# Optimization experiments

Measured on AMD Instinct MI355X. Metric: run time of the kernel, lower is better.

## Reference

```python
import math, functools
import jax, jax.numpy as jnp
from jax import lax

D_MODEL = 1024
BATCH = 8
SEQ = 2048
DEPTH = 1
DEC_BATCH = 32
DEC_SEQ = 8
PAST_LEN = 8192
PAGE_SIZE = 128

N_HEADS = 8
N_KV_HEADS = 2
HEAD_DIM = 64
GROUP = N_HEADS // N_KV_HEADS
ATTN_WIDTH = N_HEADS * HEAD_DIM
KV_WIDTH = N_KV_HEADS * HEAD_DIM
ATTN_SCALE = HEAD_DIM ** -0.5
N_IDX_HEADS = 4
IDX_DIM = 64
IDX_SCALE = (IDX_DIM * N_IDX_HEADS) ** -0.5
TOPK_MAX = 256
Q_BLOCK = 128
N_BUCKETS = 32
MAX_DISTANCE = 128
D_CONV = 512
CONV_WIDTH = 3
N_KEYS = 128
N_EXPERTS = N_KEYS * N_KEYS
PEER_HEADS = 8
PEER_KEY_DIM = 128
PEER_HALF = PEER_KEY_DIM // 2
PEER_TOPK_HALF = 16
PEER_TOPK = 16
PEER_BLOCK = 128
DN_ALPHA = (2 * DEPTH) ** 0.25
DN_BETA = (8 * DEPTH) ** -0.25
LN_EPS = 1e-5
MIX_WIDTHS = (ATTN_WIDTH, KV_WIDTH, KV_WIDTH, N_IDX_HEADS * IDX_DIM, N_IDX_HEADS, IDX_DIM,
              D_CONV, D_CONV, D_CONV, D_MODEL, D_MODEL)
D_MIX_IN = sum(MIX_WIDTHS)


def layer_norm(x, g, b):
    xf = x.astype(jnp.float32)
    mu = jnp.mean(xf, axis=-1, keepdims=True)
    var = jnp.mean(jnp.square(xf - mu), axis=-1, keepdims=True)
    return ((xf - mu) * lax.rsqrt(var + LN_EPS)).astype(x.dtype) * g + b


def split_columns(proj):
    parts, start = [], 0
    for w in MIX_WIDTHS:
        parts.append(proj[..., start:start + w])
        start += w
    return parts


def t5_bucket(dist):
    n = jnp.maximum(dist, 0)
    max_exact = N_BUCKETS // 2
    nf = jnp.maximum(n, 1).astype(jnp.float32)
    large = max_exact + (jnp.log(nf / max_exact) / math.log(MAX_DISTANCE / max_exact)
                         * (N_BUCKETS - max_exact)).astype(jnp.int32)
    large = jnp.minimum(large, N_BUCKETS - 1)
    return jnp.where(n < max_exact, n, large)


def indexer_scores(qi, wi, ki, q_pos, k_pos):
    dots = jnp.einsum('bqhd,bld->bqhl', qi, ki).astype(jnp.float32)
    s = jnp.einsum('bqhl,bqh->bql', jax.nn.relu(dots), wi.astype(jnp.float32)) * IDX_SCALE
    mask = k_pos[None, :] <= q_pos[:, None]
    return jnp.where(mask[None], s, -jnp.inf)


def sparse_attend(q, kg, vg, q_pos, sel, rel_bias):
    logits = jnp.einsum('bqgrd,bqkgd->bqgrk', q, kg).astype(jnp.float32) * ATTN_SCALE
    dist = q_pos[None, :, None] - sel
    bias = rel_bias[t5_bucket(dist)]
    bias = bias.reshape(*sel.shape, N_KV_HEADS, GROUP).transpose(0, 1, 3, 4, 2)
    logits = jnp.where((dist >= 0)[:, :, None, None, :], logits + bias.astype(jnp.float32), -jnp.inf)
    p = jax.nn.softmax(logits, axis=-1).astype(vg.dtype)
    o = jnp.einsum('bqgrk,bqkgd->bqgrd', p, vg)
    return o.reshape(o.shape[0], o.shape[1], ATTN_WIDTH)


def attn_prompt(q, k, v, qi, wi, ki, rel_bias):
    B, S = q.shape[0], q.shape[1]
    n_sel = min(TOPK_MAX, S // 4)
    nblk = S // Q_BLOCK
    k_pos = jnp.arange(S)

    def block(args):
        qb, qib, wib, q_pos = args
        scores = indexer_scores(qib, wib, ki, q_pos, k_pos)
        _, sel = lax.top_k(scores, n_sel)
        kg = jax.vmap(lambda kk, ii: kk[ii])(k, sel)
        vg = jax.vmap(lambda vv, ii: vv[ii])(v, sel)
        return sparse_attend(qb, kg, vg, q_pos, sel, rel_bias)

    def to_blocks(a):
        return jnp.swapaxes(a.reshape(B, nblk, Q_BLOCK, *a.shape[2:]), 0, 1)

    pos = jnp.arange(S).reshape(nblk, Q_BLOCK)
    out = lax.map(block, (to_blocks(q), to_blocks(qi), to_blocks(wi), pos))
    return jnp.swapaxes(out, 0, 1).reshape(B, S, ATTN_WIDTH)


def gather_paged(pool, page_table, new_rows, sel):
    B, T, K = sel.shape
    past = page_table.shape[1] * PAGE_SIZE
    is_past = sel < past
    p = jnp.minimum(sel, past - 1)
    phys = jnp.take_along_axis(page_table, (p // PAGE_SIZE).reshape(B, T * K), axis=1).reshape(B, T, K)
    from_past = pool[phys, p % PAGE_SIZE]
    j = jnp.clip(sel - past, 0, new_rows.shape[1] - 1)
    from_new = jax.vmap(lambda n, i: n[i])(new_rows, j)
    return jnp.where(is_past[..., None, None], from_past, from_new)


def attn_sample(q, k_new, v_new, qi, wi, ki_new, cache_k, cache_v, cache_ki, page_table, rel_bias):
    B, T = q.shape[0], q.shape[1]
    past = page_table.shape[1] * PAGE_SIZE
    L = past + T
    n_sel = min(TOPK_MAX, L // 4)
    ki_past = cache_ki[page_table].reshape(B, past, IDX_DIM)
    ki_all = jnp.concatenate([ki_past, ki_new], axis=1)
    q_pos = past + jnp.arange(T)
    scores = indexer_scores(qi, wi, ki_all, q_pos, jnp.arange(L))
    _, sel = lax.top_k(scores, n_sel)
    kg = gather_paged(cache_k, page_table, k_new, sel)
    vg = gather_paged(cache_v, page_table, v_new, sel)
    return sparse_attend(q, kg, vg, q_pos, sel, rel_bias)


def short_conv(bg, cg, xin, prev, conv_w, conv_b):
    u = cg * xin
    up = jnp.concatenate([prev, u], axis=1)
    T = u.shape[1]
    y = conv_b + sum(up[:, j:j + T] * conv_w[j] for j in range(CONV_WIDTH))
    return bg * y, up[:, up.shape[1] - (CONV_WIDTH - 1):]


def peer_ffn(h, wq, k1, k2, u_tab, v_tab):
    lead = h.shape[:-1]
    hf = h.reshape(-1, D_MODEL)
    n = hf.shape[0]
    hf = jnp.pad(hf, ((0, (-n) % PEER_BLOCK), (0, 0)))

    def block(hb):
        q = (hb @ wq).reshape(-1, PEER_HEADS, 2, PEER_HALF)
        s1 = jnp.einsum('nhd,kd->nhk', q[:, :, 0], k1).astype(jnp.float32)
        s2 = jnp.einsum('nhd,kd->nhk', q[:, :, 1], k2).astype(jnp.float32)
        v1, i1 = lax.top_k(s1, PEER_TOPK_HALF)
        v2, i2 = lax.top_k(s2, PEER_TOPK_HALF)
        cand = (v1[..., :, None] + v2[..., None, :]).reshape(*v1.shape[:-1], -1)
        cidx = (i1[..., :, None] * N_KEYS + i2[..., None, :]).reshape(*i1.shape[:-1], -1)
        sv, si = lax.top_k(cand, PEER_TOPK)
        eidx = jnp.take_along_axis(cidx, si, axis=-1)
        g = jax.nn.softmax(sv, axis=-1)
        a = jnp.einsum('nd,nhkd->nhk', hb, u_tab[eidx])
        act = (jax.nn.gelu(a.astype(jnp.float32)) * g).astype(hb.dtype)
        return jnp.einsum('nhk,nhkd->nd', act, v_tab[eidx])

    out = lax.map(block, hf.reshape(-1, PEER_BLOCK, D_MODEL))
    return out.reshape(-1, D_MODEL)[:n].reshape(*lead, D_MODEL)


def decoder_layer(x, c, prev_conv, attn_fn, w_ada, b_ada, w_in, conv_w, conv_b, w_o_attn, w_o_conv,
                  w_out, ln1_g, ln1_b, ln2_g, ln2_b, peer_wq, peer_k1, peer_k2, peer_u, peer_v):
    B, T = x.shape[0], x.shape[1]
    mod = (c @ w_ada + b_ada)[:, None, :]
    sh1, sc1, g1, sh2, sc2, g2 = jnp.split(mod, 6, axis=-1)
    h = x * (1 + sc1) + sh1
    q, k, v, qi, wi, ki, bg, cg, xin, ga, gb = split_columns(h @ w_in)
    q = q.reshape(B, T, N_KV_HEADS, GROUP, HEAD_DIM)
    k = k.reshape(B, T, N_KV_HEADS, HEAD_DIM)
    v = v.reshape(B, T, N_KV_HEADS, HEAD_DIM)
    qi = qi.reshape(B, T, N_IDX_HEADS, IDX_DIM)
    o_attn = attn_fn(q, k, v, qi, wi, ki)
    o_conv, conv_state = short_conv(bg, cg, xin, prev_conv, conv_w, conv_b)
    merged = jax.nn.sigmoid(ga) * (o_attn @ w_o_attn) + jax.nn.sigmoid(gb) * (o_conv @ w_o_conv)
    x = layer_norm(DN_ALPHA * x + g1 * (merged @ w_out), ln1_g, ln1_b)
    h2 = x * (1 + sc2) + sh2
    x = layer_norm(DN_ALPHA * x + g2 * peer_ffn(h2, peer_wq, peer_k1, peer_k2, peer_u, peer_v), ln2_g, ln2_b)
    return x, k, v, ki, conv_state


def setup_inputs(seed: int = 0) -> dict:
    key = jax.random.key(seed)
    ks = jax.random.split(key, 32)
    f32 = jnp.float32

    def nrm(k, shape, s=1.0):
        return jax.random.normal(k, shape, f32) * s

    n_pages = PAST_LEN // PAGE_SIZE
    n_used = DEC_BATCH * n_pages
    n_pool = n_used + max(1, n_used // 4)
    page_table = jax.random.permutation(ks[0], n_pool)[:n_used].reshape(DEC_BATCH, n_pages).astype(jnp.int32)
    return {
        "x_prompt": nrm(ks[1], (BATCH, SEQ, D_MODEL)),
        "x_sample": nrm(ks[2], (DEC_BATCH, DEC_SEQ, D_MODEL)),
        "c_prompt": nrm(ks[3], (BATCH, D_MODEL)),
        "c_sample": nrm(ks[4], (DEC_BATCH, D_MODEL)),
        "cache_k": nrm(ks[5], (DEPTH, n_pool, PAGE_SIZE, N_KV_HEADS, HEAD_DIM)),
        "cache_v": nrm(ks[6], (DEPTH, n_pool, PAGE_SIZE, N_KV_HEADS, HEAD_DIM)),
        "cache_kidx": nrm(ks[7], (DEPTH, n_pool, PAGE_SIZE, IDX_DIM)),
        "state_conv": nrm(ks[8], (DEPTH, DEC_BATCH, CONV_WIDTH - 1, D_CONV)),
        "page_table": page_table,
        "rel_bias": nrm(ks[9], (N_BUCKETS, N_HEADS), 0.5),
        "w_ada": nrm(ks[10], (DEPTH, D_MODEL, 6 * D_MODEL), 0.5 * D_MODEL ** -0.5),
        "b_ada": nrm(ks[11], (DEPTH, 6 * D_MODEL), 0.01),
        "w_in": nrm(ks[12], (DEPTH, D_MODEL, D_MIX_IN), D_MODEL ** -0.5),
        "conv_w": nrm(ks[13], (DEPTH, CONV_WIDTH, D_CONV), CONV_WIDTH ** -0.5),
        "conv_b": nrm(ks[14], (DEPTH, D_CONV), 0.01),
        "w_o_attn": nrm(ks[15], (DEPTH, ATTN_WIDTH, D_MODEL), DN_BETA * ATTN_WIDTH ** -0.5),
        "w_o_conv": nrm(ks[16], (DEPTH, D_CONV, D_MODEL), DN_BETA * D_CONV ** -0.5),
        "w_out": nrm(ks[17], (DEPTH, D_MODEL, D_MODEL), DN_BETA * D_MODEL ** -0.5),
        "ln1_g": 1.0 + nrm(ks[18], (DEPTH, D_MODEL), 0.02),
        "ln1_b": nrm(ks[19], (DEPTH, D_MODEL), 0.02),
        "ln2_g": 1.0 + nrm(ks[20], (DEPTH, D_MODEL), 0.02),
        "ln2_b": nrm(ks[21], (DEPTH, D_MODEL), 0.02),
        "peer_wq": nrm(ks[22], (DEPTH, D_MODEL, PEER_HEADS * PEER_KEY_DIM), D_MODEL ** -0.5),
        "peer_k1": nrm(ks[23], (DEPTH, N_KEYS, PEER_HALF), PEER_HALF ** -0.5),
        "peer_k2": nrm(ks[24], (DEPTH, N_KEYS, PEER_HALF), PEER_HALF ** -0.5),
        "peer_u": nrm(ks[25], (DEPTH, N_EXPERTS, D_MODEL), D_MODEL ** -0.5),
        "peer_v": nrm(ks[26], (DEPTH, N_EXPERTS, D_MODEL), DN_BETA * (PEER_HEADS * PEER_TOPK) ** -0.5),
    }


def reference(x_prompt, x_sample, c_prompt, c_sample, cache_k, cache_v, cache_kidx, state_conv, page_table,
              rel_bias, w_ada, b_ada, w_in, conv_w, conv_b, w_o_attn, w_o_conv, w_out, ln1_g, ln1_b,
              ln2_g, ln2_b, peer_wq, peer_k1, peer_k2, peer_u, peer_v):
    xp, xs = x_prompt, x_sample
    kp_l, vp_l, kip_l, cp_l, ks_l, vs_l, kis_l, cs_l = [], [], [], [], [], [], [], []
    for l in range(DEPTH):
        lw = (w_ada[l], b_ada[l], w_in[l], conv_w[l], conv_b[l], w_o_attn[l], w_o_conv[l], w_out[l],
              ln1_g[l], ln1_b[l], ln2_g[l], ln2_b[l], peer_wq[l], peer_k1[l], peer_k2[l], peer_u[l], peer_v[l])
        prev0 = jnp.zeros((xp.shape[0], CONV_WIDTH - 1, D_CONV), xp.dtype)
        fn_p = functools.partial(attn_prompt, rel_bias=rel_bias)
# ... rest of the reference not shown
```

## Files before the change

kernel.hip:

```cpp
#include <hip/hip_runtime.h>
#include <cstdio>
#include <cstdint>

#ifndef N_LAUNCHES
#define N_LAUNCHES 1
#endif

typedef unsigned short bf16_t;
typedef short bf16x8 __attribute__((ext_vector_type(8)));
typedef float f32x4 __attribute__((ext_vector_type(4)));
typedef float f32x16 __attribute__((ext_vector_type(16)));
typedef unsigned u32x4 __attribute__((ext_vector_type(4)));
typedef unsigned u32x2 __attribute__((ext_vector_type(2)));
#define LAS __attribute__((address_space(3)))

constexpr int D = 1024, NB_P = 8, SEQ = 2048, NB_S = 32, TS = 8, PAST = 8192, PAGE = 128, NPAGES = 64;
constexpr int NTP = NB_P * SEQ;
constexpr int NTS = NB_S * TS;
constexpr int NT = NTP + NTS;
constexpr int NMIX = 4676, NMIXP = 4736;
constexpr int C_Q = 0, C_K = 512, C_V = 640, C_QI = 768, C_KI = 1024, C_BG = 1088, C_CG = 1600, C_XIN = 2112, C_GA = 2624, C_GB = 3648, C_WI = 4672;
constexpr int NSEL = 256;
constexpr float ATTN_SCALE = 0.125f, IDX_SCALE = 0.0625f;
constexpr float DN_ALPHA = 1.189207115002721f, LN_EPS = 1e-5f;
// ... 157 lines not shown
__device__ __forceinline__ int mod_row(int m) { return m < NTP ? (m >> 11) : NB_P + ((m - NTP) >> 3); }

constexpr int P0_MOD_ITEMS = 96;
constexpr int P0_T_WIN = 16 * 74, P0_T_WOA = 8 * 16, P0_T_WOC = 8 * 16, P0_T_WOUT = 16 * 16, P0_T_WQ = 16 * 16;
constexpr int P0_T_ITEMS = P0_T_WIN + P0_T_WOA + P0_T_WOC + P0_T_WOUT + P0_T_WQ;
constexpr int P0_CVT_ITEMS = 2 * (16384 * 1024 / 8192);
constexpr int P0_MISC_ITEMS = 1;
constexpr int P0_ITEMS = P0_MOD_ITEMS + P0_T_ITEMS + P0_CVT_ITEMS + P0_MISC_ITEMS;

__device__ __forceinline__ void p0_mod_item(const Frame& F, int ng) {
    LAS float* cs = (LAS float*)F.lds;
    LAS float* red = (LAS float*)(F.lds + 40 * 256 * 4);
    float acc[40];
#pragma unroll
    for (int r = 0; r < 40; ++r) acc[r] = 0.f;
    const int n = ng * 64 + F.lane;
    for (int kc = 0; kc < 4; ++kc) {
        __syncthreads();
#pragma unroll 1
        for (int hb = 0; hb < 2; ++hb) {
            float cv[10];
#pragma unroll
            for (int i = 0; i < 10; ++i) { const int e = F.tid + (hb * 10 + i) * NTHREADS; const int r = e >> 8, k = e & 255; cv[i] = (r < 8) ? F.c_p[r * D + kc * 256 + k] : F.c_s[(r - 8) * D + kc * 256 + k]; }
#pragma unroll
            for (int i = 0; i < 10; ++i) cs[F.tid + (hb * 10 + i) * NTHREADS] = cv[i];
        }
        __syncthreads();
        float wvv[32];
#pragma unroll
        for (int kk = 0; kk < 32; ++kk) wvv[kk] = F.w_ada[(size_t)(kc * 256 + F.wave * 32 + kk) * 6144 + n];
#pragma unroll
        for (int kk = 0; kk < 32; ++kk) {
            const int kl = F.wave * 32 + kk;
#pragma unroll
            for (int r = 0; r < 40; ++r) acc[r] += cs[r * 256 + kl] * wvv[kk];
        }
    }
#pragma unroll
    for (int r = 0; r < 40; ++r) red[(F.wave * 40 + r) * 64 + F.lane] = acc[r];
    __syncthreads();
    for (int e = F.tid; e < 40 * 64; e += NTHREADS) {
        const int r = e >> 6, l = e & 63; float s = F.b_ada[ng * 64 + l];
#pragma unroll
        for (int w = 0; w < 8; ++w) s += red[(w * 40 + r) * 64 + l];
        F.MOD[r * 6144 + ng * 64 + l] = s;
    }
    __syncthreads();
}
__device__ __forceinline__ void p0_transpose_tile(const Frame& F, const float* W, int N, int K, bf16_t* Wt, int kt, int nt, bool permute) {
    LAS bf16_t* tile = (LAS bf16_t*)F.lds;
    __syncthreads();
    { const int k = F.tid >> 3, c0 = (F.tid & 7) * 8;
      const float* rp = W + (size_t)(kt * 64 + k) * N + nt * 64 + c0;
      const f32x4 z = {0.f, 0.f, 0.f, 0.f};
      const f32x4 v0 = (nt * 64 + c0 < N) ? *(const f32x4*)rp : z, v1 = (nt * 64 + c0 + 4 < N) ? *(const f32x4*)(rp + 4) : z;
#pragma unroll
      for (int j = 0; j < 4; ++j) { tile[k * 66 + c0 + j] = f2bf(v0[j]); tile[k * 66 + c0 + 4 + j] = f2bf(v1[j]); } }
    __syncthreads();
    { const int nl = F.tid >> 3, k0 = (F.tid & 7) * 8; const int n = nt * 64 + nl;
      if (n < N) {
          int nd = n; if (permute) nd = (n < 1024) ? n : (n < 1028 ? C_WI + (n - 1024) : n - 4);
          unsigned p[4];
#pragma unroll
          for (int j = 0; j < 4; ++j) p[j] = (unsigned)tile[(k0 + 2 * j) * 66 + nl] | ((unsigned)tile[(k0 + 2 * j + 1) * 66 + nl] << 16);
          *(u32x4*)(Wt + (size_t)nd * K + kt * 64 + k0) = (u32x4){p[0], p[1], p[2], p[3]};
      } }
}
constexpr int P0_CVT32_ITEMS = 2 * (16384 / 32);
constexpr int P0_OTHER = P0_T_ITEMS + P0_CVT32_ITEMS + 1;
__device__ __forceinline__ void p0_other_item(const Frame& F, int i) {
    if (i < P0_T_ITEMS) {
        if (i < P0_T_WIN) { p0_transpose_tile(F, F.w_in, NMIX, D, F.WIN, i / 74, i % 74, true); return; }
        i -= P0_T_WIN;
        if (i < P0_T_WOA) { p0_transpose_tile(F, F.w_o_attn, D, 512, F.WOA, i / 16, i % 16, false); return; }
        i -= P0_T_WOA;
        if (i < P0_T_WOC) { p0_transpose_tile(F, F.w_o_conv, D, 512, F.WOC, i / 16, i % 16, false); return; }
        i -= P0_T_WOC;
        if (i < P0_T_WOUT) { p0_transpose_tile(F, F.w_out, D, D, F.WOUT, i / 16, i % 16, false); return; }
        i -= P0_T_WOUT;
        p0_transpose_tile(F, F.peer_wq, D, D, F.WQ, i / 16, i % 16, false); return;
    }
    i -= P0_T_ITEMS;
    if (i < P0_CVT32_ITEMS) {
        const float* src = (i < 512) ? F.peer_u : F.peer_v;
        unsigned char* dst = F.ws + ((i < 512) ? WS_PU8 : WS_PV8); float* sinv = (float*)(F.ws + ((i < 512) ? WS_SU : WS_SV));
        const int row0 = (i & 511) * 32 + F.wave * 4;
        f32x4 v[4][4];
#pragma unroll
        for (int rr = 0; rr < 4; ++rr)
#pragma unroll
            for (int q = 0; q < 4; ++q) v[rr][q] = *(const f32x4*)(src + (size_t)(row0 + rr) * D + F.lane * 16 + q * 4);
#pragma unroll
        for (int rr = 0; rr < 4; ++rr) {
            float am = 0.f;
#pragma unroll
            for (int q = 0; q < 4; ++q)
#pragma unroll
                for (int e = 0; e < 4; ++e) am = fmaxf(am, fabsf(v[rr][q][e]));
            am = wave_max(am);
            const float sc = am > 0.f ? 224.f / am : 1.f;
            unsigned wd[4];
#pragma unroll
            for (int q = 0; q < 4; ++q) { int t = 0; t = __builtin_amdgcn_cvt_pk_fp8_f32(v[rr][q][0] * sc, v[rr][q][1] * sc, t, false); t = __builtin_amdgcn_cvt_pk_fp8_f32(v[rr][q][2] * sc, v[rr][q][3] * sc, t, true); wd[q] = (unsigned)t; }
            *(u32x4*)(dst + (size_t)(row0 + rr) * D + F.lane * 16) = (u32x4){wd[0], wd[1], wd[2], wd[3]};
            if (F.lane == 0) sinv[row0 + rr] = am > 0.f ? am * (1.f / 224.f) : 1.f;
        }
        return;
    }
    for (int e = F.tid; e < (4864 - NMIX) * D; e += NTHREADS) F.WIN[(size_t)NMIX * D + e] = 0;
    for (int e = F.tid; e < 128 * 64; e += NTHREADS) { F.K1[e] = f2bf(F.peer_k1[e]); F.K2[e] = f2bf(F.peer_k2[e]); }
}
__device__ __forceinline__ void p0_prologue(const Frame& F) {
    constexpr int NMODWG = P0_MOD_ITEMS, HEAD = 8;
    if (F.G <= NMODWG) {
        for (int it = F.bid; it < P0_MOD_ITEMS + P0_OTHER; it += F.G) { if (it < P0_MOD_ITEMS) p0_mod_item(F, it); else p0_other_item(F, it - P0_MOD_ITEMS); }
        return;
    }
    const int nfree = F.G - NMODWG;
    int head_items = HEAD * nfree; if (head_items > P0_OTHER) head_items = P0_OTHER;
    if (F.bid < NMODWG) p0_mod_item(F, F.bid);
    else for (int j = F.bid - NMODWG; j < head_items; j += nfree) p0_other_item(F, j);
    for (int j = head_items + F.bid; j < P0_OTHER; j += F.G) p0_other_item(F, j);
}

__device__ __forceinline__ void p1_modulate(const Frame& F) {
    const int stride = F.G * 8;
    for (int m0 = F.bid * 8 + F.wave; m0 < NT; m0 += 2 * stride) {
        f32x4 xv[2][4], sv[2][4], hv[2][4];
#pragma unroll
        for (int rr = 0; rr < 2; ++rr) {
            const int m = (m0 + rr * stride < NT) ? m0 + rr * stride : m0;
            const float* xr = x_row(F, m); const float* mr = F.MOD + (size_t)mod_row(m) * 6144;
#pragma unroll
            for (int q = 0; q < 4; ++q) {
                const int e = (q >> 1) * 512 + F.lane * 8 + (q & 1) * 4;
                xv[rr][q] = *(const f32x4*)(xr + e); sv[rr][q] = *(const f32x4*)(mr + 1024 + e); hv[rr][q] = *(const f32x4*)(mr + e);
            }
        }
#pragma unroll
        for (int rr = 0; rr < 2; ++rr) {
            const int m = m0 + rr * stride;
            if (m >= NT) continue;
#pragma unroll
            for (int hlf = 0; hlf < 2; ++hlf) {
                const f32x4 a = xv[rr][2 * hlf] * (sv[rr][2 * hlf] + 1.f) + hv[rr][2 * hlf], b2 = xv[rr][2 * hlf + 1] * (sv[rr][2 * hlf + 1] + 1.f) + hv[rr][2 * hlf + 1];
                *(u32x4*)(F.H1 + (size_t)m * D + hlf * 512 + F.lane * 8) = (u32x4){cvt_pk_bf16(a[0], a[1]), cvt_pk_bf16(a[2], a[3]), cvt_pk_bf16(b2[0], b2[1]), cvt_pk_bf16(b2[2], b2[3])};
            }
        }
    }
}

constexpr int BM = 256, BN = 128, BK = 64;
constexpr int XPANEL = BM * 32 + 32, WPANEL = BN * 32 + 32;
constexpr int XSTAGE = 4 * XPANEL, WSTAGE = 4 * WPANEL, GSTAGE = XSTAGE + WSTAGE;
__device__ __forceinline__ void gemm_accum(const Frame& F, f32x16 (&acc)[2][2], const bf16_t* __restrict__ X, int ldx, const bf16_t* __restrict__ W, int ldw, int K, int m0, int n0) {
    const int tid = F.tid, lane = F.lane, r = lane & 31, h = lane >> 5, wm = F.wave >> 1, wn = F.wave & 1;
    u32x4 xr[4], wr[2];
    const int nk = K / BK;
    const int crow = tid >> 3, ckc = tid & 7;
    const bf16_t* xg = X + (size_t)(m0 + crow) * ldx + ckc * 8;
    const bf16_t* wg = W + (size_t)(n0 + crow) * ldw + ckc * 8;
    const int ldso = (ckc >> 1) * 1  ;
    const int xoff = ldso * XPANEL + crow * 32 + (ckc & 1) * 16;
    const int woff = ldso * WPANEL + crow * 32 + (ckc & 1) * 16;
#pragma unroll
    for (int i = 0; i < 4; ++i) xr[i] = *(const u32x4*)(xg + (size_t)(64 * i) * ldx);
#pragma unroll
    for (int i = 0; i < 2; ++i) wr[i] = *(const u32x4*)(wg + (size_t)(64 * i) * ldw);
    __syncthreads();
    for (int kt = 0; kt < nk; ++kt) {
        LAS unsigned char* st = F.lds + (kt & 1) * GSTAGE;
#pragma unroll
        for (int i = 0; i < 4; ++i) *(LAS u32x4*)(st + xoff + i * 64 * 32) = xr[i];
#pragma unroll
        for (int i = 0; i < 2; ++i) *(LAS u32x4*)(st + XSTAGE + woff + i * 64 * 32) = wr[i];
        __syncthreads();
        if (kt + 1 < nk) {
#pragma unroll
            for (int i = 0; i < 4; ++i) xr[i] = *(const u32x4*)(xg + (size_t)(64 * i) * ldx + (kt + 1) * BK);
#pragma unroll
            for (int i = 0; i < 2; ++i) wr[i] = *(const u32x4*)(wg + (size_t)(64 * i) * ldw + (kt + 1) * BK);
        }
#pragma unroll
        for (int s = 0; s < 4; ++s) {
            bf16x8 a[2], b[2];
#pragma unroll
            for (int ni = 0; ni < 2; ++ni) a[ni] = *(LAS bf16x8*)(st + XSTAGE + s * WPANEL + (wn * 64 + ni * 32 + r) * 32 + h * 16);
#pragma unroll
// ... 1053 lines not shown
    float sv[16]; int se[16];
#pragma unroll
    for (int p = 0; p < 16; ++p) {
        float best = c[0]; int bi = 0;
#pragma unroll
        for (int i = 1; i < 16; ++i) { const bool gt = c[i] > best; best = gt ? c[i] : best; bi = gt ? i : bi; }
        const int bj = (int)((ptrs >> (4 * bi)) & 15ull);
        sv[p] = best; se[p] = (int)TI[r1 + bi] * 128 + (int)TI[r2 + bj];
        const float nv = (bj < 15) ? TV[r1 + bi] + TV[r2 + bj + 1] : -INFINITY;
        ptrs += (bj < 15) ? (1ull << (4 * bi)) : 0ull;
#pragma unroll
        for (int i = 0; i < 16; ++i) c[i] = (i == bi) ? nv : c[i];
    }
    const float mx0 = sv[0]; float den = 0.f;
#pragma unroll
    for (int p = 0; p < 16; ++p) { sv[p] = __expf(sv[p] - mx0); den += sv[p]; }
    const float dinv = 1.f / den;
    int* eo = F.EIDX + (size_t)tok * NEXP_SEL + head * 16; float* go = F.GW + (size_t)tok * NEXP_SEL + head * 16;
#pragma unroll
    for (int p = 0; p < 16; ++p) { eo[p] = se[p]; go[p] = sv[p] * dinv; }
}
constexpr int PR_ROW = 129, PR_ROWS = 256 + 4;
__device__ __forceinline__ void p9_route(const Frame& F) {
    LAS float* SC = (LAS float*)F.lds;
    LAS float* TV = (LAS float*)(F.lds + PR_ROWS * PR_ROW * 4);
    LAS unsigned char* TI = (LAS unsigned char*)(F.lds + PR_ROWS * PR_ROW * 4 + PR_ROWS * 17 * 4);
    const int lane = F.lane, r = lane & 31, h = lane >> 5;
    const int nunits = (NTP / 32) * 2;
    int k = 0;
    for (int it = F.bid; it < nunits; it += F.G, ++k) {
        const int tok0 = (it >> 1) * 32, hg = it & 1;
        const int ts = NTP + F.bid + F.G * (k >> 2), kh = k & 3;
        const bool has_s = ts < NT;
        __syncthreads();
        {
            const int head = hg * 4 + (F.wave >> 1), half = F.wave & 1;
            const bf16_t* KK = half ? F.K2 : F.K1;
            bf16x8 Bq[4], Bs[4];
#pragma unroll
            for (int s = 0; s < 4; ++s) Bq[s] = *(const bf16x8*)(F.QP + (size_t)(tok0 + r) * D + head * 128 + half * 64 + s * 16 + h * 8);
            const bool swave = has_s && F.wave < 4;
            if (swave) {
#pragma unroll
                for (int s = 0; s < 4; ++s) Bs[s] = *(const bf16x8*)(F.QP + (size_t)ts * D + (2 * kh + (F.wave >> 1)) * 128 + half * 64 + s * 16 + h * 8);
            }
#pragma unroll
            for (int kt = 0; kt < 4; ++kt) {
                f32x16 c, cs;
#pragma unroll
                for (int e = 0; e < 16; ++e) { c[e] = 0.f; cs[e] = 0.f; }
#pragma unroll
                for (int s = 0; s < 4; ++s) {
                    const bf16x8 Ak = *(const bf16x8*)(KK + (size_t)(kt * 32 + r) * 64 + s * 16 + h * 8);
                    c = __builtin_amdgcn_mfma_f32_32x32x16_bf16(Ak, Bq[s], c, 0, 0, 0);
                    if (swave) cs = __builtin_amdgcn_mfma_f32_32x32x16_bf16(Ak, Bs[s], cs, 0, 0, 0);
                }
#pragma unroll
                for (int e = 0; e < 16; ++e) { const int key = kt * 32 + (e & 3) + 8 * (e >> 2) + 4 * h; SC[(r * 8 + F.wave) * PR_ROW + key] = c[e]; }
                if (swave && r == 0) {
#pragma unroll
                    for (int e = 0; e < 16; ++e) { const int key = kt * 32 + (e & 3) + 8 * (e >> 2) + 4 * h; SC[(256 + F.wave) * PR_ROW + key] = cs[e]; }
                }
            }
        }
        __syncthreads();
        if (F.tid < 256 || (has_s && F.tid < 260)) p9_row_top16(SC + F.tid * PR_ROW, TV, TI, F.tid);
        __syncthreads();
        if (F.tid < 128) {
            const int tk = F.tid >> 2, hs = F.tid & 3;
            const int r1 = (tk * 8 + hs * 2) * 17;
            p9_pair_top16(F, TV, TI, r1, r1 + 17, tok0 + tk, hg * 4 + hs);
        } else if (has_s && F.tid < 130) {
            const int hs = F.tid - 128;
            const int r1 = (256 + hs * 2) * 17;
            p9_pair_top16(F, TV, TI, r1, r1 + 17, ts, 2 * kh + hs);
        }
    }
}

constexpr int TPW = 65, PAIRS_MAX = 9 * 128, PK = 4;
constexpr int P10_HROW = 1024 + 64;
constexpr int P10_H = 0;
constexpr int P10_SH = 32 * P10_HROW;
constexpr int P10_VROW = 2048 + 64;
constexpr int P10_STG = P10_SH + 128;
constexpr int P10_HIST = P10_STG + 8 * 4 * P10_VROW;
typedef short s16x4 __attribute__((ext_vector_type(4)));
__device__ __forceinline__ long pack64(unsigned lo, unsigned hi) { return (long)(((unsigned long long)hi << 32) | (unsigned long long)lo); }
__device__ __forceinline__ void fp8x16_to_bf16(const u32x4 v, u32x4& lo, u32x4& hi) {
    unsigned o[8];
#pragma unroll
    for (int i = 0; i < 4; ++i) {
        const f32x2_t a = __builtin_amdgcn_cvt_pk_f32_fp8((int)v[i], false), b2 = __builtin_amdgcn_cvt_pk_f32_fp8((int)v[i], true);
        o[2 * i] = cvt_pk_bf16(a[0], a[1]); o[2 * i + 1] = cvt_pk_bf16(b2[0], b2[1]);
    }
    lo = (u32x4){o[0], o[1], o[2], o[3]}; hi = (u32x4){o[4], o[5], o[6], o[7]};
}
__device__ __forceinline__ void p10_peer(const Frame& F) {
    const int lane = F.lane, w = F.wave;
    unsigned char* ws = F.ws;
    const unsigned char* PU8 = ws + WS_PU8; const unsigned char* PV8 = ws + WS_PV8;
    const float* SU = (const float*)(ws + WS_SU); const float* SV = (const float*)(ws + WS_SV);
    const unsigned char* H8 = ws + WS_H8; const float* SH = (const float*)(ws + WS_SH);
  for (int blk = F.bid; blk < NT / TPW; blk += F.G) {
    const int tok0 = blk * TPW;
    LAS unsigned* hist = (LAS unsigned*)(F.lds + P10_HIST) + w * 128;
    LAS unsigned char* stg = F.lds + P10_STG + w * (4 * P10_VROW);
    LAS float* SHl = (LAS float*)(F.lds + P10_SH);
    unsigned* SE0 = (unsigned*)(ws + WS_SE) + ((size_t)blk * 8 + w) * PAIRS_MAX;
    float* SG0 = (float*)(ws + WS_SG) + ((size_t)blk * 8 + w) * PAIRS_MAX;
    const int ntok = (w == 0) ? 9 : 8;
    const int r16 = lane & 15, q4 = lane >> 4;
#pragma unroll 1
    for (int pass = 0; pass < 3; ++pass) {
        const int kbase = pass * PK, nk = (ntok - kbase < PK) ? (ntok - kbase > 0 ? ntok - kbase : 0) : PK, npairs = nk * 128;
        __syncthreads();
        for (int c = F.tid; c < 32 * 64; c += NTHREADS) {
            const int row = c >> 6, tl = 32 * pass + row;
            if (tl < TPW) *(LAS u32x4*)(F.lds + P10_H + row * P10_HROW + (c & 63) * 16) = *(const u32x4*)(H8 + (size_t)(tok0 + tl) * D + (size_t)(c & 63) * 16);
        }
        if (F.tid < 32 && 32 * pass + F.tid < TPW) SHl[F.tid] = SH[tok0 + 32 * pass + F.tid];
        __syncthreads();
        if (nk <= 0) continue;
        unsigned* SE = SE0 + pass * (PK * 128); float* SG = SG0 + pass * (PK * 128);
        hist[lane] = 0u; hist[lane + 64] = 0u;
        int ex[8];
#pragma unroll
        for (int i = 0; i < 8; ++i) {
            const int p = lane + 64 * i;
            ex[i] = -1;
            if (p < npairs) { ex[i] = F.EIDX[(size_t)(tok0 + w + 8 * (kbase + (p >> 7))) * NEXP_SEL + (p & 127)]; atomicAdd((unsigned*)&hist[ex[i] >> 7], 1u); }
        }
        {
            const unsigned c0 = hist[2 * lane], c1 = hist[2 * lane + 1];
            unsigned incl = c0 + c1;
#pragma unroll
            for (int o = 1; o < 64; o <<= 1) { const unsigned t = __shfl_up(incl, o); if (lane >= o) incl += t; }
            const unsigned excl = incl - (c0 + c1);
            hist[2 * lane] = excl; hist[2 * lane + 1] = excl + c0;
        }
#pragma unroll
        for (int i = 0; i < 8; ++i) {
            const int p = lane + 64 * i;
            if (p < npairs) {
                const unsigned pos = atomicAdd((unsigned*)&hist[ex[i] >> 7], 1u);
                SE[pos] = (unsigned)ex[i] | ((unsigned)(p >> 7) << 14);
                SG[pos] = F.GW[(size_t)(tok0 + w + 8 * (kbase + (p >> 7))) * NEXP_SEL + (p & 127)];
            }
        }
        asm volatile("s_waitcnt vmcnt(0)" ::: "memory");
        f32x4 acc[16];
#pragma unroll
        for (int c = 0; c < 16; ++c) acc[c] = (f32x4){0.f, 0.f, 0.f, 0.f};
#pragma unroll 1
        for (int c0 = 0; c0 < npairs; c0 += 64) {
            const int wv = (int)SE[c0 + lane]; const int gv = __float_as_int(SG[c0 + lane]);
#pragma unroll 1
            for (int j0 = 0; j0 < 64; j0 += 16) {
                const int wr = __shfl(wv, j0 + r16);
                const int er = wr & 16383, sr = wr >> 14;
                const float gr = __int_as_float(__shfl(gv, j0 + r16));
                const unsigned char* ur = PU8 + (size_t)er * D + q4 * 16;
                u32x4 Ub[16];
#pragma unroll
                for (int t = 0; t < 16; ++t) Ub[t] = *(const u32x4*)(ur + t * 64);
                const float suv = SU[er], svv = SV[er];
                u32x4 V8[2][4];
#pragma unroll
                for (int k = 0; k < 4; ++k) V8[0][k] = *(const u32x4*)(PV8 + (size_t)(__builtin_amdgcn_readlane(wv, j0 + k) & 16383) * D + lane * 16);
                LAS const unsigned char* hr = F.lds + P10_H + (w + 8 * sr) * P10_HROW + q4 * 16;
                const float shv = SHl[w + 8 * sr];
                f32x4 C0 = {0.f, 0.f, 0.f, 0.f}, C1 = {0.f, 0.f, 0.f, 0.f};
#pragma unroll
                for (int t = 0; t < 16; ++t) {
                    const u32x4 hh = *(LAS const u32x4*)(hr + t * 64);
                    C0 = __builtin_amdgcn_mfma_f32_16x16x32_fp8_fp8(pack64(hh[0], hh[1]), pack64(Ub[t][0], Ub[t][1]), C0, 0, 0, 0);
                    C1 = __builtin_amdgcn_mfma_f32_16x16x32_fp8_fp8(pack64(hh[2], hh[3]), pack64(Ub[t][2], Ub[t][3]), C1, 0, 0, 0);
                }
                C0 = C0 + C1;
                const int rsel = lane & 3;
                const float dv = (rsel == 0 ? C0[0] : (rsel == 1 ? C0[1] : (rsel == 2 ? C0[2] : C0[3]))) * (suv * shv);
                const int actv = __float_as_int(gelu_tanh(dv) * (gr * svv));
#pragma unroll
                for (int sg = 0; sg < 4; ++sg) {
                    if (sg + 1 < 4) {
#pragma unroll
                        for (int k = 0; k < 4; ++k) V8[(sg + 1) & 1][k] = *(const u32x4*)(PV8 + (size_t)(__builtin_amdgcn_readlane(wv, j0 + 4 * (sg + 1) + k) & 16383) * D + lane * 16);
                    }
#pragma unroll
                    for (int k = 0; k < 4; ++k) {
                        u32x4 lo, hi; fp8x16_to_bf16(V8[sg & 1][k], lo, hi);
                        *(LAS u32x4*)(stg + k * P10_VROW + lane * 32) = lo;
                        *(LAS u32x4*)(stg + k * P10_VROW + lane * 32 + 16) = hi;
                    }
                    float a4[4];
#pragma unroll
                    for (int k = 0; k < 4; ++k) {
                        const int p = 4 * sg + k;
                        const float actk = __int_as_float(__builtin_amdgcn_readlane(actv, 16 * (p >> 2) + p));
                        const int slot = __builtin_amdgcn_readlane(wv, j0 + p) >> 14;
                        a4[k] = (slot == (lane & 3)) ? actk : 0.f;
                    }
                    const u32x2 apk = (u32x2){cvt_pk_bf16(a4[0], a4[1]), cvt_pk_bf16(a4[2], a4[3])};
                    s16x4 Aop; __builtin_memcpy(&Aop, &apk, 8);
                    LAS const unsigned char* tb = stg + ((lane & 15) >> 2) * P10_VROW + ((lane >> 4) * 16 + (lane & 3) * 4) * 2;
#pragma unroll
                    for (int c = 0; c < 16; ++c) {
                        const s16x4 Bop = __builtin_amdgcn_ds_read_tr16_b64_v4i16((LAS s16x4*)(tb + c * 128));
                        acc[c] = __builtin_amdgcn_mfma_f32_4x4x4bf16_1k(Aop, Bop, acc[c], 0, 0, 0);
                    }
                }
            }
        }
        float x1v[PK][16];
#pragma unroll
        for (int k = 0; k < PK; ++k) {
            const int m = tok0 + w + 8 * (kbase + (k < nk ? k : 0));
#pragma unroll
            for (int c = 0; c < 16; ++c) x1v[k][c] = F.T1[(size_t)m * D + c * 64 + lane];
        }
#pragma unroll
        for (int k = 0; k < PK; ++k) {
            if (k >= nk) continue;
            const int m = tok0 + w + 8 * (kbase + k);
            const float* mr = F.MOD + (size_t)mod_row(m) * 6144 + 5120;
            float tv[16]; float s = 0.f;
#pragma unroll
            for (int c = 0; c < 16; ++c) { const float t = x1v[k][c] * DN_ALPHA + mr[c * 64 + lane] * acc[c][k]; tv[c] = t; s += t; }
            const float mean = wave_sum(s) * (1.f / D);
            float q = 0.f;
#pragma unroll
            for (int c = 0; c < 16; ++c) { tv[c] -= mean; q += tv[c] * tv[c]; }
            const float rstd = rsqrtf(wave_sum(q) * (1.f / D) + LN_EPS);
            float* yo = (m < NTP) ? F.out + O_YP + (size_t)m * D : F.out + O_YS + (size_t)(m - NTP) * D;
#pragma unroll
            for (int c = 0; c < 16; ++c) yo[c * 64 + lane] = tv[c] * rstd * F.ln2_g[c * 64 + lane] + F.ln2_b[c * 64 + lane];
        }
    }
  }
}

constexpr int N_PHASES = 11;
__global__ void __launch_bounds__(NTHREADS, 2) fwd_kernel(Args args) {
    extern __shared__ __attribute__((aligned(16))) unsigned char lds_raw[];
    Frame F;
    F.lds = (LAS unsigned char*)lds_raw;
    F.tid = threadIdx.x; F.lane = F.tid & 63; F.wave = __builtin_amdgcn_readfirstlane(F.tid >> 6); F.G = gridDim.x; F.bid = blockIdx.x;
    F.x_p = (const float*)args.in[0]; F.x_s = (const float*)args.in[1]; F.c_p = (const float*)args.in[2]; F.c_s = (const float*)args.in[3];
    F.cache_k = (const float*)args.in[4]; F.cache_v = (const float*)args.in[5]; F.cache_ki = (const float*)args.in[6]; F.state_conv = (const float*)args.in[7];
    F.page_table = (const int*)args.in[8]; F.rel_bias = (const float*)args.in[9]; F.w_ada = (const float*)args.in[10]; F.b_ada = (const float*)args.in[11];
    F.w_in = (const float*)args.in[12]; F.conv_w = (const float*)args.in[13]; F.conv_b = (const float*)args.in[14]; F.w_o_attn = (const float*)args.in[15];
    F.w_o_conv = (const float*)args.in[16]; F.w_out = (const float*)args.in[17]; F.ln1_g = (const float*)args.in[18]; F.ln1_b = (const float*)args.in[19];
    F.ln2_g = (const float*)args.in[20]; F.ln2_b = (const float*)args.in[21]; F.peer_wq = (const float*)args.in[22]; F.peer_k1 = (const float*)args.in[23];
    F.peer_k2 = (const float*)args.in[24]; F.peer_u = (const float*)args.in[25]; F.peer_v = (const float*)args.in[26];
    F.out = args.out;
    unsigned char* ws = args.ws; F.ws = ws;
    F.MOD = (float*)(ws + WS_MOD); F.WIN = (bf16_t*)(ws + WS_WIN); F.WOA = (bf16_t*)(ws + WS_WOA); F.WOC = (bf16_t*)(ws + WS_WOC);
    F.WOUT = (bf16_t*)(ws + WS_WOUT); F.WQ = (bf16_t*)(ws + WS_WQ); F.K1 = (bf16_t*)(ws + WS_K1); F.K2 = (bf16_t*)(ws + WS_K2);
    F.PU = (bf16_t*)(ws + WS_PU); F.PV = (bf16_t*)(ws + WS_PV); F.H1 = (bf16_t*)(ws + WS_H1); F.PROJ = (bf16_t*)(ws + WS_PROJ);
    F.WI = (float*)(ws + WS_WI); F.SEL = (int*)(ws + WS_SEL); F.OATT = (bf16_t*)(ws + WS_OATT); F.OCONV = (bf16_t*)(ws + WS_OCONV);
    F.MERGED = (bf16_t*)(ws + WS_MERGED); F.T1 = (float*)(ws + WS_T1); F.H2 = (bf16_t*)(ws + WS_H2); F.QP = (bf16_t*)(ws + WS_QP);
    F.EIDX = (int*)(ws + WS_EIDX); F.GW = (float*)(ws + WS_GW);
    volatile LAS unsigned* misc = (volatile LAS unsigned*)(F.lds + LDS_MISC);
    if (F.tid < 16) misc[F.tid] = 0u;
    __syncthreads();
    XcdBarrier bar; bar.bar = (unsigned*)(ws + WS_CTL); bar.x = 0; bar.st = misc;
    const int lo = args.ph_lo, hi = args.ph_hi;
    if (hi - lo > 1) bar = xcd_barrier_post((unsigned*)(ws + WS_CTL), misc);
#define IN(k) (lo <= (k) && (k) < hi)
#define SEAM(k) do { if (IN(k) && IN((k) + 1)) xcd_barrier(bar); } while (0)
    if (IN(0)) p0_prologue(F);       SEAM(0);
    if (IN(1)) p1_modulate(F);       SEAM(1);
    if (IN(2)) p2_gemm_in(F);        SEAM(2);
    if (IN(3)) p3_index(F);          SEAM(3);
    if (IN(4)) p4_attention(F);      SEAM(4);
    if (IN(5)) p5_gemm_merge(F);     SEAM(5);
    if (IN(6)) p6_gemm_out(F);       SEAM(6);
    if (IN(7)) p7_ln1(F);            SEAM(7);
    if (IN(8)) p8_gemm_q(F);         SEAM(8);
    if (IN(9)) p9_route(F);          SEAM(9);
    if (IN(10)) p10_peer(F);
#undef IN
#undef SEAM
}

extern "C" void kernel_launch(void* const* d_in, const int* in_sizes, int n_in, void* d_out, int out_size, void* d_ws, size_t ws_size, hipStream_t stream) {
    static int grid = 0;
    if (grid == 0) {
        if (n_in != 27 || (size_t)out_size != O_END || ws_size < WS_END) { fprintf(stderr, "kernel_launch: unexpected shapes (n_in %d out %d ws %zu)\n", n_in, out_size, ws_size); grid = -1; return; }
        int dev = 0, cus = 0;
        if (hipGetDevice(&dev) != hipSuccess || hipDeviceGetAttribute(&cus, hipDeviceAttributeMultiprocessorCount, dev) != hipSuccess) { grid = -1; return; }
        if (hipFuncSetAttribute((const void*)fwd_kernel, hipFuncAttributeMaxDynamicSharedMemorySize, LDS_BYTES) != hipSuccess) { fprintf(stderr, "kernel_launch: hipFuncSetAttribute failed\n"); grid = -1; return; }
        (void)hipGetLastError();
        grid = cus < 256 ? cus : 256;
    }
// ... 13 lines not shown
```

Baseline: 1.451 ms.

## Quantize PEER expert weights to FP4 and use scaled f8f6f4 MFMA

Converts the PEER down (u) and up (v) expert weight tables from FP8 to packed FP4 with per-row scales, halving their storage and the gather traffic in the retrieval loop. The down-projection now uses the 16x16x128 f8f6f4 scaled MFMA with FP8 activations against FP4 weights. The up-projection drops the LDS staging and bf16 transposes, unpacking FP4 in registers and accumulating with 4x4x1 f32 MFMAs. The retrieval loop is also restructured to software-pipeline the expert index, U and V loads one group ahead. This gives up numerical accuracy in the expert weights, which may exceed tolerance, and issues many more small f32 MFMAs.

```diff
diff --git a/kernel.hip b/kernel.hip
--- a/kernel.hip
+++ b/kernel.hip
@@ -263,28 +263,43 @@
     }
     i -= P0_T_ITEMS;
     if (i < P0_CVT32_ITEMS) {
-        const float* src = (i < 512) ? F.peer_u : F.peer_v;
-        unsigned char* dst = F.ws + ((i < 512) ? WS_PU8 : WS_PV8); float* sinv = (float*)(F.ws + ((i < 512) ? WS_SU : WS_SV));
+        const bool isu = i < 512;
+        const float* src = isu ? F.peer_u : F.peer_v;
+        unsigned char* dst = F.ws + (isu ? WS_PU8 : WS_PV8); float* sinv = (float*)(F.ws + (isu ? WS_SU : WS_SV));
         const int row0 = (i & 511) * 32 + F.wave * 4;
-        f32x4 v[4][4];
-#pragma unroll
-        for (int rr = 0; rr < 4; ++rr)
-#pragma unroll
-            for (int q = 0; q < 4; ++q) v[rr][q] = *(const f32x4*)(src + (size_t)(row0 + rr) * D + F.lane * 16 + q * 4);
+        float v[4][16];
+        if (isu) {
+#pragma unroll
+            for (int rr = 0; rr < 4; ++rr)
+#pragma unroll
+                for (int q = 0; q < 4; ++q) {
+                    const f32x4 t = *(const f32x4*)(src + (size_t)(row0 + rr) * D + F.lane * 16 + q * 4);
+                    v[rr][4 * q] = t[0]; v[rr][4 * q + 1] = t[1]; v[rr][4 * q + 2] = t[2]; v[rr][4 * q + 3] = t[3];
+                }
+        } else {
+#pragma unroll
+            for (int rr = 0; rr < 4; ++rr)
+#pragma unroll
+                for (int c = 0; c < 16; ++c) v[rr][c] = src[(size_t)(row0 + rr) * D + c * 64 + F.lane];
+        }
 #pragma unroll
         for (int rr = 0; rr < 4; ++rr) {
             float am = 0.f;
 #pragma unroll
-            for (int q = 0; q < 4; ++q)
-#pragma unroll
-                for (int e = 0; e < 4; ++e) am = fmaxf(am, fabsf(v[rr][q][e]));
+            for (int c = 0; c < 16; ++c) am = fmaxf(am, fabsf(v[rr][c]));
             am = wave_max(am);
-            const float sc = am > 0.f ? 224.f / am : 1.f;
-            unsigned wd[4];
-#pragma unroll
-            for (int q = 0; q < 4; ++q) { int t = 0; t = __builtin_amdgcn_cvt_pk_fp8_f32(v[rr][q][0] * sc, v[rr][q][1] * sc, t, false); t = __builtin_amdgcn_cvt_pk_fp8_f32(v[rr][q][2] * sc, v[rr][q][3] * sc, t, true); wd[q] = (unsigned)t; }
-            *(u32x4*)(dst + (size_t)(row0 + rr) * D + F.lane * 16) = (u32x4){wd[0], wd[1], wd[2], wd[3]};
-            if (F.lane == 0) sinv[row0 + rr] = am > 0.f ? am * (1.f / 224.f) : 1.f;
+            const float sc = am > 0.f ? 6.f / am : 1.f;
+            unsigned w0 = 0u, w1 = 0u;
+            w0 = __builtin_amdgcn_cvt_scalef32_pk_fp4_f32(w0, v[rr][0] * sc, v[rr][1] * sc, 1.0f, 0);
+            w0 = __builtin_amdgcn_cvt_scalef32_pk_fp4_f32(w0, v[rr][2] * sc, v[rr][3] * sc, 1.0f, 1);
+            w0 = __builtin_amdgcn_cvt_scalef32_pk_fp4_f32(w0, v[rr][4] * sc, v[rr][5] * sc, 1.0f, 2);
+            w0 = __builtin_amdgcn_cvt_scalef32_pk_fp4_f32(w0, v[rr][6] * sc, v[rr][7] * sc, 1.0f, 3);
+            w1 = __builtin_amdgcn_cvt_scalef32_pk_fp4_f32(w1, v[rr][8] * sc, v[rr][9] * sc, 1.0f, 0);
+            w1 = __builtin_amdgcn_cvt_scalef32_pk_fp4_f32(w1, v[rr][10] * sc, v[rr][11] * sc, 1.0f, 1);
+            w1 = __builtin_amdgcn_cvt_scalef32_pk_fp4_f32(w1, v[rr][12] * sc, v[rr][13] * sc, 1.0f, 2);
+            w1 = __builtin_amdgcn_cvt_scalef32_pk_fp4_f32(w1, v[rr][14] * sc, v[rr][15] * sc, 1.0f, 3);
+            *(u32x2*)(dst + (size_t)(row0 + rr) * 512 + F.lane * 8) = (u32x2){w0, w1};
+            if (F.lane == 0) sinv[row0 + rr] = am > 0.f ? am * (1.f / 6.f) : 1.f;
         }
         return;
     }
@@ -1504,20 +1519,8 @@
 constexpr int P10_HROW = 1024 + 64;
 constexpr int P10_H = 0;
 constexpr int P10_SH = 32 * P10_HROW;
-constexpr int P10_VROW = 2048 + 64;
-constexpr int P10_STG = P10_SH + 128;
-constexpr int P10_HIST = P10_STG + 8 * 4 * P10_VROW;
-typedef short s16x4 __attribute__((ext_vector_type(4)));
-__device__ __forceinline__ long pack64(unsigned lo, unsigned hi) { return (long)(((unsigned long long)hi << 32) | (unsigned long long)lo); }
-__device__ __forceinline__ void fp8x16_to_bf16(const u32x4 v, u32x4& lo, u32x4& hi) {
-    unsigned o[8];
-#pragma unroll
-    for (int i = 0; i < 4; ++i) {
-        const f32x2_t a = __builtin_amdgcn_cvt_pk_f32_fp8((int)v[i], false), b2 = __builtin_amdgcn_cvt_pk_f32_fp8((int)v[i], true);
-        o[2 * i] = cvt_pk_bf16(a[0], a[1]); o[2 * i + 1] = cvt_pk_bf16(b2[0], b2[1]);
-    }
-    lo = (u32x4){o[0], o[1], o[2], o[3]}; hi = (u32x4){o[4], o[5], o[6], o[7]};
-}
+constexpr int P10_HIST = P10_SH + 128;
+typedef int i32x8 __attribute__((ext_vector_type(8)));
 __device__ __forceinline__ void p10_peer(const Frame& F) {
     const int lane = F.lane, w = F.wave;
     unsigned char* ws = F.ws;
@@ -1527,7 +1530,6 @@
   for (int blk = F.bid; blk < NT / TPW; blk += F.G) {
     const int tok0 = blk * TPW;
     LAS unsigned* hist = (LAS unsigned*)(F.lds + P10_HIST) + w * 128;
-    LAS unsigned char* stg = F.lds + P10_STG + w * (4 * P10_VROW);
     LAS float* SHl = (LAS float*)(F.lds + P10_SH);
     unsigned* SE0 = (unsigned*)(ws + WS_SE) + ((size_t)blk * 8 + w) * PAIRS_MAX;
     float* SG0 = (float*)(ws + WS_SG) + ((size_t)blk * 8 + w) * PAIRS_MAX;
@@ -1574,65 +1576,60 @@
         f32x4 acc[16];
 #pragma unroll
         for (int c = 0; c < 16; ++c) acc[c] = (f32x4){0.f, 0.f, 0.f, 0.f};
+        const int ngr = npairs >> 4;
+        const unsigned char* up = PU8 + q4 * 16;
+        const unsigned char* vp = PV8 + lane * 8;
+        int wr = (int)SE[r16]; float gr = SG[r16];
+        int wrn = (int)SE[(ngr > 1 ? 16 : 0) + r16]; float grn = SG[(ngr > 1 ? 16 : 0) + r16];
+        u32x4 U[8]; u32x2 V[16]; float suv, svv;
+        {
+            const int er = wr & 16383;
+#pragma unroll
+            for (int t = 0; t < 8; ++t) U[t] = *(const u32x4*)(up + (size_t)er * 512 + t * 64);
+            suv = SU[er]; svv = SV[er];
+        }
+#pragma unroll
+        for (int k = 0; k < 16; ++k) V[k] = *(const u32x2*)(vp + (size_t)(__builtin_amdgcn_readlane(wr, k) & 16383) * 512);
 #pragma unroll 1
-        for (int c0 = 0; c0 < npairs; c0 += 64) {
-            const int wv = (int)SE[c0 + lane]; const int gv = __float_as_int(SG[c0 + lane]);
-#pragma unroll 1
-            for (int j0 = 0; j0 < 64; j0 += 16) {
-                const int wr = __shfl(wv, j0 + r16);
-                const int er = wr & 16383, sr = wr >> 14;
-                const float gr = __int_as_float(__shfl(gv, j0 + r16));
-                const unsigned char* ur = PU8 + (size_t)er * D + q4 * 16;
-                u32x4 Ub[16];
-#pragma unroll
-                for (int t = 0; t < 16; ++t) Ub[t] = *(const u32x4*)(ur + t * 64);
-                const float suv = SU[er], svv = SV[er];
-                u32x4 V8[2][4];
-#pragma unroll
-                for (int k = 0; k < 4; ++k) V8[0][k] = *(const u32x4*)(PV8 + (size_t)(__builtin_amdgcn_readlane(wv, j0 + k) & 16383) * D + lane * 16);
-                LAS const unsigned char* hr = F.lds + P10_H + (w + 8 * sr) * P10_HROW + q4 * 16;
-                const float shv = SHl[w + 8 * sr];
-                f32x4 C0 = {0.f, 0.f, 0.f, 0.f}, C1 = {0.f, 0.f, 0.f, 0.f};
-#pragma unroll
-                for (int t = 0; t < 16; ++t) {
-                    const u32x4 hh = *(LAS const u32x4*)(hr + t * 64);
-                    C0 = __builtin_amdgcn_mfma_f32_16x16x32_fp8_fp8(pack64(hh[0], hh[1]), pack64(Ub[t][0], Ub[t][1]), C0, 0, 0, 0);
-                    C1 = __builtin_amdgcn_mfma_f32_16x16x32_fp8_fp8(pack64(hh[2], hh[3]), pack64(Ub[t][2], Ub[t][3]), C1, 0, 0, 0);
-                }
-                C0 = C0 + C1;
-                const int rsel = lane & 3;
-                const float dv = (rsel == 0 ? C0[0] : (rsel == 1 ? C0[1] : (rsel == 2 ? C0[2] : C0[3]))) * (suv * shv);
-                const int actv = __float_as_int(gelu_tanh(dv) * (gr * svv));
-#pragma unroll
-                for (int sg = 0; sg < 4; ++sg) {
-                    if (sg + 1 < 4) {
-#pragma unroll
-                        for (int k = 0; k < 4; ++k) V8[(sg + 1) & 1][k] = *(const u32x4*)(PV8 + (size_t)(__builtin_amdgcn_readlane(wv, j0 + 4 * (sg + 1) + k) & 16383) * D + lane * 16);
-                    }
-#pragma unroll
-                    for (int k = 0; k < 4; ++k) {
-                        u32x4 lo, hi; fp8x16_to_bf16(V8[sg & 1][k], lo, hi);
-                        *(LAS u32x4*)(stg + k * P10_VROW + lane * 32) = lo;
-                        *(LAS u32x4*)(stg + k * P10_VROW + lane * 32 + 16) = hi;
-                    }
-                    float a4[4];
-#pragma unroll
-                    for (int k = 0; k < 4; ++k) {
-                        const int p = 4 * sg + k;
-                        const float actk = __int_as_float(__builtin_amdgcn_readlane(actv, 16 * (p >> 2) + p));
-                        const int slot = __builtin_amdgcn_readlane(wv, j0 + p) >> 14;
-                        a4[k] = (slot == (lane & 3)) ? actk : 0.f;
-                    }
-                    const u32x2 apk = (u32x2){cvt_pk_bf16(a4[0], a4[1]), cvt_pk_bf16(a4[2], a4[3])};
-                    s16x4 Aop; __builtin_memcpy(&Aop, &apk, 8);
-                    LAS const unsigned char* tb = stg + ((lane & 15) >> 2) * P10_VROW + ((lane >> 4) * 16 + (lane & 3) * 4) * 2;
-#pragma unroll
-                    for (int c = 0; c < 16; ++c) {
-                        const s16x4 Bop = __builtin_amdgcn_ds_read_tr16_b64_v4i16((LAS s16x4*)(tb + c * 128));
-                        acc[c] = __builtin_amdgcn_mfma_f32_4x4x4bf16_1k(Aop, Bop, acc[c], 0, 0, 0);
-                    }
-                }
-            }
+        for (int gi = 0; gi < ngr; ++gi) {
+            const int sr = wr >> 14;
+            LAS const unsigned char* hr = F.lds + P10_H + (w + 8 * sr) * P10_HROW + q4 * 16;
+            const float shv = SHl[w + 8 * sr];
+            f32x4 C0 = {0.f, 0.f, 0.f, 0.f}, C1 = {0.f, 0.f, 0.f, 0.f};
+#pragma unroll
+            for (int t = 0; t < 8; ++t) {
+                const u32x4 h0 = *(LAS const u32x4*)(hr + t * 128), h1 = *(LAS const u32x4*)(hr + t * 128 + 64);
+                const i32x8 Aop = {(int)h0[0], (int)h0[1], (int)h0[2], (int)h0[3], (int)h1[0], (int)h1[1], (int)h1[2], (int)h1[3]};
+                const i32x8 Bop = {(int)U[t][0], (int)U[t][1], (int)U[t][2], (int)U[t][3], 0, 0, 0, 0};
+                if (t & 1) C1 = __builtin_amdgcn_mfma_scale_f32_16x16x128_f8f6f4(Aop, Bop, C1, 0, 4, 0, 0x7f7f7f7f, 0, 0x7f7f7f7f);
+                else       C0 = __builtin_amdgcn_mfma_scale_f32_16x16x128_f8f6f4(Aop, Bop, C0, 0, 4, 0, 0x7f7f7f7f, 0, 0x7f7f7f7f);
+            }
+            C0 = C0 + C1;
+            const int rsel = lane & 3;
+            const float dv = (rsel == 0 ? C0[0] : (rsel == 1 ? C0[1] : (rsel == 2 ? C0[2] : C0[3]))) * (suv * shv);
+            const int actv = __float_as_int(gelu_tanh(dv) * (gr * svv));
+            {
+                const int er = wrn & 16383;
+#pragma unroll
+                for (int t = 0; t < 8; ++t) U[t] = *(const u32x4*)(up + (size_t)er * 512 + t * 64);
+                suv = SU[er]; svv = SV[er];
+            }
+            const int g2 = (gi + 2 < ngr) ? gi + 2 : 0;
+            const int wr2 = (int)SE[g2 * 16 + r16]; const float gr2 = SG[g2 * 16 + r16];
+#pragma unroll
+            for (int k = 0; k < 16; ++k) {
+                const float actk = __int_as_float(__builtin_amdgcn_readlane(actv, 16 * (k >> 2) + k));
+                const int slot = __builtin_amdgcn_readlane(wr, k) >> 14;
+                const float aw = (slot == (lane & 3)) ? actk : 0.f;
+                const u32x2 vv = V[k];
+                V[k] = *(const u32x2*)(vp + (size_t)(__builtin_amdgcn_readlane(wrn, k) & 16383) * 512);
+#define P10_VSTEP(J) { const f32x2_t tv = __builtin_amdgcn_cvt_scalef32_pk_f32_fp4(vv[(J) >> 2], 1.0f, (J) & 3); \
+                       acc[2 * (J)] = __builtin_amdgcn_mfma_f32_4x4x1f32(aw, tv[0], acc[2 * (J)], 0, 0, 0); \
+                       acc[2 * (J) + 1] = __builtin_amdgcn_mfma_f32_4x4x1f32(aw, tv[1], acc[2 * (J) + 1], 0, 0, 0); }
+                P10_VSTEP(0) P10_VSTEP(1) P10_VSTEP(2) P10_VSTEP(3) P10_VSTEP(4) P10_VSTEP(5) P10_VSTEP(6) P10_VSTEP(7)
+#undef P10_VSTEP
+            }
+            wr = wrn; gr = grn; wrn = wr2; grn = gr2;
         }
         float x1v[PK][16];
 #pragma unroll
```

Result: faster. 1.385 ms (-4.5%).
